# Optimization experiments

Measured on AMD Instinct MI355X. Metric: run time of the kernel, lower is better.

Reference implementation:

```python
import jax
import jax.numpy as jnp
from jax import lax

D_MODEL = 1024
BATCH = 8
SEQ = 2048
DEPTH = 4
DEC_BATCH = 128
DEC_SEQ = 4

N_MEM = 256
RW_HEADS = 12
RW_HEAD = 64
D_RW = RW_HEADS * RW_HEAD
W_LORA = 64
A_LORA = 64
V_LORA = 32
G_LORA = 128
RW_COLS = 3 * D_RW + W_LORA + A_LORA + G_LORA
GN_EPS = 64e-5
LRU_BLOCKS = 12
LRU_BW = 64
D_LRU = LRU_BLOCKS * LRU_BW
CONV_W = 4
LRU_C = 8.0
XA_HEADS = 4
XA_HEAD = 128
D_XA = XA_HEADS * XA_HEAD
N_BRANCH = 3
D_IN = RW_COLS + 2 * D_LRU + D_XA + N_BRANCH * D_MODEL
IN_SPLITS = (RW_COLS, RW_COLS + D_LRU, RW_COLS + 2 * D_LRU, RW_COLS + 2 * D_LRU + D_XA)
RW_SPLITS = (D_RW, 2 * D_RW, 3 * D_RW, 3 * D_RW + W_LORA, 3 * D_RW + W_LORA + A_LORA)
D_FF = ((-(-8 * D_MODEL // 3) + 255) // 256) * 256
ALPHA = (2 * DEPTH) ** 0.25
BETA = (8 * DEPTH) ** -0.25
LN_EPS = 1e-5


f32 = jnp.float32


def _layer_norm(x, g, b, eps=LN_EPS):
    xf = x.astype(f32)
    mu = jnp.mean(xf, axis=-1, keepdims=True)
    var = jnp.mean(jnp.square(xf - mu), axis=-1, keepdims=True)
    return ((xf - mu) * lax.rsqrt(var + eps) * g.astype(f32) + b.astype(f32)).astype(x.dtype)


def _token_shift(p, prev, mu):
    p_prev = jnp.concatenate([prev[:, None].astype(p.dtype), p[:, :-1]], axis=1)
    return p + (p_prev - p) * mu


def _wkv7_scan(r, decay, k, v, kk, a, s0):
    def step(S, inp):
        r_t, w_t, k_t, v_t, kk_t, a_t = inp
        sa = jnp.einsum('bhvk,bhk->bhv', S, -kk_t)
        S = (S * w_t[:, :, None, :] + sa[..., None] * (kk_t * a_t)[:, :, None, :]
             + v_t[..., None] * k_t[:, :, None, :])
        y = jnp.einsum('bhvk,bhk->bhv', S, r_t)
        return S, y
    xs = tuple(jnp.moveaxis(t.astype(f32), 1, 0) for t in (r, decay, k, v, kk, a))
    S, ys = lax.scan(step, s0.astype(f32), xs)
    return jnp.moveaxis(ys, 0, 1), S


def _rwkv7_branch(l, p_rw, shift_prev, s0, v_first, P):
    B, T, _ = p_rw.shape
    xs = _token_shift(p_rw, shift_prev, P['rw_mu'][l])
    r, k, v, wd, ad, gd = jnp.split(xs, RW_SPLITS, axis=-1)
    w = -jax.nn.softplus(-(P['rw_w0'][l] + jnp.tanh(wd) @ P['rw_w2'][l])) - 0.5
    decay = jnp.exp(-jnp.exp(w.astype(f32)))
    a = jax.nn.sigmoid(P['rw_a0'][l] + ad @ P['rw_a2'][l])
    g = jax.nn.sigmoid(gd) @ P['rw_g2'][l]
    if l == 0:
        v_first = v
    else:
        j = l - 1
        v = v + (v_first - v) * jax.nn.sigmoid(P['rw_v0'][j] + (v @ P['rw_v1'][j]) @ P['rw_v2'][j])
    heads = lambda t: t.reshape(B, T, RW_HEADS, RW_HEAD)
    kk = heads(k * P['rw_kk'][l]).astype(f32)
    kk = kk / jnp.maximum(jnp.sqrt(jnp.sum(kk * kk, axis=-1, keepdims=True)), 1e-12)
    k = k * (1 + (a - 1) * P['rw_ka'][l])
    rh, kh, vh = heads(r), heads(k), heads(v)
    y, s_new = _wkv7_scan(rh, heads(decay), kh, vh, kk, heads(a), s0)
    y = _layer_norm(y.astype(p_rw.dtype), P['rw_gn_g'][l].reshape(RW_HEADS, RW_HEAD),
                    P['rw_gn_b'][l].reshape(RW_HEADS, RW_HEAD), GN_EPS)
    bonus = jnp.sum(rh * kh * P['rw_rk'][l], axis=-1, keepdims=True) * vh
    out = ((y + bonus).reshape(B, T, D_RW) * g) @ P['w_rw_out'][l]
    return out, v_first, s_new.astype(p_rw.dtype)


def _lin_combine(c1, c2):
    a1, u1 = c1
    a2, u2 = c2
    return a1 * a2, a2 * u1 + u2


def _rglru_branch(l, p_lx, p_lg, conv_buf, h0, P):
    B, T, _ = p_lx.shape
    xpad = jnp.concatenate([conv_buf.astype(p_lx.dtype), p_lx], axis=1)
    w = P['lru_conv_w'][l]
    xc = P['lru_conv_b'][l] + w[CONV_W - 1] * p_lx
    for j in range(CONV_W - 1):
        xc = xc + w[j] * xpad[:, j:j + T]
    xh = xc.reshape(B, T, LRU_BLOCKS, LRU_BW)
    rg = jax.nn.sigmoid(jnp.einsum('btni,nij->btnj', xh, P['lru_w_rg'][l])
                        + P['lru_b_rg'][l].reshape(LRU_BLOCKS, LRU_BW))
    ig = jax.nn.sigmoid(jnp.einsum('btni,nij->btnj', xh, P['lru_w_ig'][l])
                        + P['lru_b_ig'][l].reshape(LRU_BLOCKS, LRU_BW))
    log_a = -LRU_C * rg.astype(f32) * jax.nn.softplus(
        -P['lru_lambda'][l].astype(f32)).reshape(LRU_BLOCKS, LRU_BW)
    a = jnp.exp(log_a).reshape(B, T, D_LRU)
    u = (jnp.sqrt(-jnp.expm1(2.0 * log_a)) * (ig * xh).astype(f32)).reshape(B, T, D_LRU)
    a_cum, u_cum = lax.associative_scan(_lin_combine, (a, u), axis=1)
    h = a_cum * h0.astype(f32)[:, None] + u_cum
    out = (h.astype(p_lg.dtype) * jax.nn.gelu(p_lg)) @ P['w_lru_out'][l]
    return out, xpad[:, T:], h[:, -1].astype(p_lx.dtype)


def _memory_branch(l, q, mem_k, mem_v, P):
    B, T, _ = q.shape
    qh = q.reshape(B, T, XA_HEADS, XA_HEAD)
    s = jnp.einsum('bthd,bmhd->bhtm', qh, mem_k.astype(q.dtype)).astype(f32) * (XA_HEAD ** -0.5)
    p = jax.nn.softmax(s, axis=-1).astype(q.dtype)
    o = jnp.einsum('bhtm,bmhd->bthd', p, mem_v.astype(q.dtype)).reshape(B, T, D_XA)
    return o @ P['w_xa_out'][l]


def _layer(l, x, mem_k, mem_v, shift_prev, s0, conv_buf, h0, v_first, P):
    proj = x @ P['w_in'][l]
    p_rw, p_lx, p_lg, q, gates = jnp.split(proj, IN_SPLITS, axis=-1)
    o_rw, v_first, s_new = _rwkv7_branch(l, p_rw, shift_prev, s0, v_first, P)
    o_lru, conv_new, h_new = _rglru_branch(l, p_lx, p_lg, conv_buf, h0, P)
    o_xa = _memory_branch(l, q, mem_k, mem_v, P)
    g_rw, g_lru, g_xa = jnp.split(jax.nn.sigmoid(gates), N_BRANCH, axis=-1)
    mix = (g_rw * o_rw + g_lru * o_lru + g_xa * o_xa) @ P['w_o'][l]
    x = _layer_norm(ALPHA * x + mix, P['ln1_g'][l], P['ln1_b'][l])
    u, gt = jnp.split(x @ P['w_ffn_in'][l], 2, axis=-1)
    ffn = (jax.nn.silu(gt) * u) @ P['w_ffn_out'][l]
    x = _layer_norm(ALPHA * x + ffn, P['ln2_g'][l], P['ln2_b'][l])
    return x, v_first, p_rw[:, -1], s_new, conv_new, h_new


def _trunk(x, mem_k, mem_v, shift, wkv, conv, h, P):
    v_first = None
    n_sh, n_wkv, n_conv, n_h = [], [], [], []
    for l in range(DEPTH):
        x, v_first, s_sh, s_wkv, s_conv, s_h = _layer(
            l, x, mem_k[l], mem_v[l], shift[l], wkv[l], conv[l], h[l], v_first, P)
        n_sh.append(s_sh)
        n_wkv.append(s_wkv)
        n_conv.append(s_conv)
        n_h.append(s_h)
    return x, jnp.stack(n_sh), jnp.stack(n_wkv), jnp.stack(n_conv), jnp.stack(n_h)


def _nrm(k, shape, scale):
    return jax.random.normal(k, shape, f32) * scale


def setup_inputs(seed: int = 0) -> dict:
    key = jax.random.key(seed)
    ks = iter(jax.random.split(key, 48))
    nk = lambda: next(ks)
    u_lam = jax.random.uniform(nk(), (DEPTH, D_LRU), f32, 0.9, 0.999)
    s_lam = u_lam ** (1.0 / LRU_C)
    d = {}
    d['x_prompt'] = _nrm(nk(), (BATCH, SEQ, D_MODEL), 1.0)
    d['x_sample'] = _nrm(nk(), (DEC_BATCH, DEC_SEQ, D_MODEL), 1.0)
    d['mem_prompt'] = _nrm(nk(), (BATCH, N_MEM, D_MODEL), 1.0)
    d['state_rwkv_shift'] = _nrm(nk(), (DEPTH, DEC_BATCH, RW_COLS), 1.0)
    d['state_rwkv_wkv'] = _nrm(nk(), (DEPTH, DEC_BATCH, RW_HEADS, RW_HEAD, RW_HEAD), 0.3)
    d['state_lru_conv'] = _nrm(nk(), (DEPTH, DEC_BATCH, CONV_W - 1, D_LRU), 1.0)
    d['state_lru_h'] = _nrm(nk(), (DEPTH, DEC_BATCH, D_LRU), 0.5)
    d['cache_mem_k'] = _nrm(nk(), (DEPTH, DEC_BATCH, N_MEM, XA_HEADS, XA_HEAD), 1.0)
    d['cache_mem_v'] = _nrm(nk(), (DEPTH, DEC_BATCH, N_MEM, XA_HEADS, XA_HEAD), 1.0)
    d['w_in'] = _nrm(nk(), (DEPTH, D_MODEL, D_IN), D_MODEL ** -0.5)
    d['rw_mu'] = jax.random.uniform(nk(), (DEPTH, RW_COLS), f32, 0.0, 1.0)
    d['rw_w0'] = jax.random.uniform(nk(), (DEPTH, D_RW), f32, -4.0, 1.0)
    d['rw_w2'] = _nrm(nk(), (DEPTH, W_LORA, D_RW), 0.5 * W_LORA ** -0.5)
    d['rw_a0'] = _nrm(nk(), (DEPTH, D_RW), 0.5)
    d['rw_a2'] = _nrm(nk(), (DEPTH, A_LORA, D_RW), A_LORA ** -0.5)
    d['rw_g2'] = _nrm(nk(), (DEPTH, G_LORA, D_RW), G_LORA ** -0.5)
    d['rw_v0'] = _nrm(nk(), (DEPTH - 1, D_RW), 0.5)
    d['rw_v1'] = _nrm(nk(), (DEPTH - 1, D_RW, V_LORA), D_RW ** -0.5)
    d['rw_v2'] = _nrm(nk(), (DEPTH - 1, V_LORA, D_RW), V_LORA ** -0.5)
    d['rw_kk'] = 0.85 + _nrm(nk(), (DEPTH, D_RW), 0.05)
    d['rw_ka'] = 1.0 + _nrm(nk(), (DEPTH, D_RW), 0.05)
    d['rw_rk'] = _nrm(nk(), (DEPTH, RW_HEADS, RW_HEAD), 0.1)
    d['rw_gn_g'] = 1.0 + _nrm(nk(), (DEPTH, D_RW), 0.02)
    d['rw_gn_b'] = _nrm(nk(), (DEPTH, D_RW), 0.02)
    d['w_rw_out'] = _nrm(nk(), (DEPTH, D_RW, D_MODEL), D_RW ** -0.5)
    d['lru_conv_w'] = _nrm(nk(), (DEPTH, CONV_W, D_LRU), CONV_W ** -0.5)
    d['lru_conv_b'] = _nrm(nk(), (DEPTH, D_LRU), 0.02)
    d['lru_w_rg'] = _nrm(nk(), (DEPTH, LRU_BLOCKS, LRU_BW, LRU_BW), LRU_BW ** -0.5)
    d['lru_b_rg'] = _nrm(nk(), (DEPTH, D_LRU), 0.1)
    d['lru_w_ig'] = _nrm(nk(), (DEPTH, LRU_BLOCKS, LRU_BW, LRU_BW), LRU_BW ** -0.5)
    d['lru_b_ig'] = _nrm(nk(), (DEPTH, D_LRU), 0.1)
    d['lru_lambda'] = jnp.log(s_lam) - jnp.log1p(-s_lam)
    d['w_lru_out'] = _nrm(nk(), (DEPTH, D_LRU, D_MODEL), D_LRU ** -0.5)
    d['w_mem_kv'] = _nrm(nk(), (DEPTH, D_MODEL, 2 * D_XA), D_MODEL ** -0.5)
    d['w_xa_out'] = _nrm(nk(), (DEPTH, D_XA, D_MODEL), D_XA ** -0.5)
    d['w_o'] = _nrm(nk(), (DEPTH, D_MODEL, D_MODEL), BETA * D_MODEL ** -0.5)
    d['ln1_g'] = 1.0 + _nrm(nk(), (DEPTH, D_MODEL), 0.02)
    d['ln1_b'] = _nrm(nk(), (DEPTH, D_MODEL), 0.02)
    d['w_ffn_in'] = _nrm(nk(), (DEPTH, D_MODEL, 2 * D_FF), D_MODEL ** -0.5)
    d['w_ffn_out'] = _nrm(nk(), (DEPTH, D_FF, D_MODEL), BETA * D_FF ** -0.5)
# ... rest of the reference not shown
```

## Files before the change

kernel.hip:

```cpp
#include <hip/hip_runtime.h>
#include <hip/hip_cooperative_groups.h>
#include <cstdio>
#include <type_traits>
namespace cg = cooperative_groups;

typedef unsigned short bf16_t;
typedef __attribute__((ext_vector_type(8))) short bf16x8;
typedef __attribute__((ext_vector_type(4))) float f32x4;

constexpr int D = 1024, MP = 16384, MS = 512, MT = 16896, NL = 4;
constexpr int DIN = 7680, DRW = 768, DLRU = 768, DXA = 512, DFF = 2816, RWC = 2560;
constexpr int C_LX = 2560, C_LG = 3328, C_Q = 4096, C_G = 4608;
constexpr int NSEQ = 136;
constexpr float ALPHA = 1.681792830507429f;

constexpr size_t O_Y = 0;
constexpr size_t O_SHP = O_Y + (size_t)MT * D;
constexpr size_t O_WKVP = O_SHP + (size_t)NL * 8 * RWC;
constexpr size_t O_CONVP = O_WKVP + (size_t)NL * 8 * 12 * 64 * 64;
constexpr size_t O_HP = O_CONVP + (size_t)NL * 8 * 3 * DLRU;
constexpr size_t O_MKP = O_HP + (size_t)NL * 8 * DLRU;
constexpr size_t O_MVP = O_MKP + (size_t)NL * 8 * 256 * 512;
constexpr size_t O_SHS = O_MVP + (size_t)NL * 8 * 256 * 512;
constexpr size_t O_WKVS = O_SHS + (size_t)NL * 128 * RWC;
// ... 492 lines not shown
  if (t - j >= 0) return bf2f(proj[(size_t)(tok - j) * DIN + C_LX + ch]);
  if (seq >= 8) return p.in[I_SCONV][(((size_t)l * 128 + (seq - 8)) * 3 + (3 + t - j)) * DLRU + ch];
  return 0.f;
}

__device__ __forceinline__ float2 ld_bf2(const bf16_t* p) {
  const unsigned u = *(const unsigned*)p;
  return make_float2(__uint_as_float(u << 16), __uint_as_float(u & 0xffff0000u));
}
__device__ __forceinline__ unsigned pk_bf2(float a, float b) { return (unsigned)f2bf(a) | ((unsigned)f2bf(b) << 16); }
__device__ __forceinline__ float2 prw_prev2(const Params& p, const bf16_t* proj, int l, int tok, int seq, int t, int c) {
  if (t > 0) return ld_bf2(proj + (size_t)(tok - 1) * DIN + c);
  if (seq >= 8) return *(const float2*)(p.in[I_SSHIFT] + ((size_t)l * 128 + (seq - 8)) * RWC + c);
  return make_float2(0.f, 0.f);
}
__device__ __forceinline__ float2 plx_back2(const Params& p, const bf16_t* proj, int l, int tok, int seq, int t, int j, int ch) {
  if (t - j >= 0) return ld_bf2(proj + (size_t)(tok - j) * DIN + C_LX + ch);
  if (seq >= 8) return *(const float2*)(p.in[I_SCONV] + (((size_t)l * 128 + (seq - 8)) * 3 + (3 + t - j)) * DLRU + ch);
  return make_float2(0.f, 0.f);
}

__device__ void phase_prep(const Params& p, int l, char* lds) {
  const int TX = tid_();
  char* ws = p.ws;
  const bf16_t* proj = (const bf16_t*)(ws + B_PROJ);
  bf16_t* L = (bf16_t*)(ws + B_LBUF);
  bf16_t* XC = (bf16_t*)(ws + B_ALRU);
  float* ubuf = (float*)(ws + B_UBUF);
  bf16_t* vmid = (bf16_t*)(ws + B_VMID);
  const float* mu = p.in[I_MU] + (size_t)l * RWC;
  const float* cw = p.in[I_CONVW] + (size_t)l * 4 * DLRU;
  const float* cb = p.in[I_CONVB] + (size_t)l * DLRU;
  const int tid = TX, lane = tid & 63, wv = tid >> 6, fr = lane & 15, fq = lane >> 4;
  for (int item = blockIdx.x; item < MT / 16; item += gridDim.x) {
    const int tokb = item * 16;
    auto body = [&](auto interior_tag) {
    constexpr bool INTR = decltype(interior_tag)::value;
#pragma unroll 8
    for (int u = tid; u < 16 * 128; u += 256) {
      const int tk = u >> 7, cp = (u & 127) * 2, tok = tokb + tk, c = 2304 + cp;
      int seq = 0, t = 16, T = 2048;
      if constexpr (!INTR) tok_info(tok, seq, t, T);
      const float2 pc = ld_bf2(proj + (size_t)tok * DIN + c);
      float2 pp;
      if constexpr (INTR) pp = ld_bf2(proj + (size_t)(tok - 1) * DIN + c); else pp = prw_prev2(p, proj, l, tok, seq, t, c);
      const float2 m2 = *(const float2*)(mu + c);
      const float x0 = pc.x + (pp.x - pc.x) * m2.x, x1 = pc.y + (pp.y - pc.y) * m2.y;
      float o0, o1;
      if (cp < 64) { o0 = tanhf(x0); o1 = tanhf(x1); }
      else if (cp < 128) { o0 = x0; o1 = x1; }
      else { o0 = sigmoidf_(x0); o1 = sigmoidf_(x1); }
      *(unsigned*)(L + (size_t)tok * 256 + cp) = pk_bf2(o0, o1);
    }
#pragma unroll 4
    for (int u = tid; u < 16 * 384; u += 256) {
      const int tk = u / 384, ch = (u % 384) * 2, tok = tokb + tk;
      int seq = 0, t = 16, T = 2048;
      if constexpr (INTR) { seq = tok >> 11; t = tok & 2047; } else tok_info(tok, seq, t, T);
      const float2 x0 = ld_bf2(proj + (size_t)tok * DIN + C_LX + ch);
      float2 x1, x2, x3;
      if constexpr (INTR) {
        x1 = ld_bf2(proj + (size_t)(tok - 1) * DIN + C_LX + ch);
        x2 = ld_bf2(proj + (size_t)(tok - 2) * DIN + C_LX + ch);
        x3 = ld_bf2(proj + (size_t)(tok - 3) * DIN + C_LX + ch);
      } else {
        x1 = plx_back2(p, proj, l, tok, seq, t, 1, ch);
        x2 = plx_back2(p, proj, l, tok, seq, t, 2, ch);
        x3 = plx_back2(p, proj, l, tok, seq, t, 3, ch);
      }
      const float2 b2 = *(const float2*)(cb + ch), w3 = *(const float2*)(cw + 3 * DLRU + ch), w2 = *(const float2*)(cw + 2 * DLRU + ch),
                   w1 = *(const float2*)(cw + DLRU + ch), w0 = *(const float2*)(cw + ch);
      const float xa = b2.x + w3.x * x0.x + w2.x * x1.x + w1.x * x2.x + w0.x * x3.x;
      const float xb_ = b2.y + w3.y * x0.y + w2.y * x1.y + w1.y * x2.y + w0.y * x3.y;
      *(float2*)(ubuf + (size_t)tok * DLRU + ch) = make_float2(xa, xb_);
      *(unsigned*)(XC + (size_t)tok * DLRU + ch) = pk_bf2(xa, xb_);
      if (t >= T - 3) {
        const size_t o = (seq < 8) ? O_CONVP + (((size_t)l * 8 + seq) * 3 + (t - (T - 3))) * DLRU
                                   : O_CONVS + (((size_t)l * 128 + (seq - 8)) * 3 + (t - (T - 3))) * DLRU;
        *(float2*)(p.out + o + ch) = x0;
      }
      if (l > 0) {
        const int c = 1536 + ch;
        const float2 pc = ld_bf2(proj + (size_t)tok * DIN + c);
        float2 pp;
        if constexpr (INTR) pp = ld_bf2(proj + (size_t)(tok - 1) * DIN + c); else pp = prw_prev2(p, proj, l, tok, seq, t, c);
        const float2 m2 = *(const float2*)(mu + c);
        const float v0 = pc.x + (pp.x - pc.x) * m2.x, v1 = pc.y + (pp.y - pc.y) * m2.y;
        *(unsigned*)(lds + (ch >> 5) * 1024 + swz(tk, (ch & 31) * 2)) = pk_bf2(v0, v1);
      }
    }
    };
    if (tokb < MP && (tokb & 2047) != 0) body(std::true_type{}); else body(std::false_type{});
    for (int tk = 0; tk < 16; ++tk) {
      const int tok = tokb + tk;
      int seq, t, T;
      tok_info(tok, seq, t, T);
      if (t == T - 1) {
        const size_t o = (seq < 8) ? O_SHP + ((size_t)l * 8 + seq) * RWC : O_SHS + ((size_t)l * 128 + (seq - 8)) * RWC;
        for (int c = tid * 2; c < RWC; c += 512) *(float2*)(p.out + o + c) = ld_bf2(proj + (size_t)tok * DIN + c);
      }
    }
    if (l > 0) {
      __syncthreads();
      const bf16_t* v1t = (const bf16_t*)(ws + W_V1T) + (size_t)(l - 1) * 32 * DRW;
      f32x4 acc0 = f32x4{0, 0, 0, 0}, acc1 = acc0;
      const int fo = swz(fr, fq * 16);
#pragma unroll
      for (int kk = 0; kk < 6; ++kk) {
        const int ks = wv * 6 + kk;
        const bf16x8 af = *(const bf16x8*)(lds + ks * 1024 + fo);
        const bf16x8 b0 = *(const bf16x8*)(v1t + (size_t)fr * DRW + ks * 32 + fq * 8);
        const bf16x8 b1 = *(const bf16x8*)(v1t + (size_t)(16 + fr) * DRW + ks * 32 + fq * 8);
        acc0 = MFMA(af, b0, acc0);
        acc1 = MFMA(af, b1, acc1);
      }
      float* red = (float*)(lds + 24576);
#pragma unroll
      for (int i = 0; i < 4; ++i) {
        red[(wv * 16 + fq * 4 + i) * 32 + fr] = acc0[i];
        red[(wv * 16 + fq * 4 + i) * 32 + 16 + fr] = acc1[i];
      }
      __syncthreads();
      {
        const int row = tid >> 4, c2 = (tid & 15) * 2;
        float s0 = 0.f, s1 = 0.f;
#pragma unroll
        for (int w = 0; w < 4; ++w) { s0 += red[(w * 16 + row) * 32 + c2]; s1 += red[(w * 16 + row) * 32 + c2 + 1]; }
        *(unsigned*)(vmid + (size_t)(tokb + row) * 32 + c2) = pk_bf2(s0, s1);
      }
      __syncthreads();
    }
  }
}

__device__ __forceinline__ void unpack4(const uint2 q, float (&o)[4]) {
  o[0] = __uint_as_float(q.x << 16); o[1] = __uint_as_float(q.x & 0xffff0000u);
  o[2] = __uint_as_float(q.y << 16); o[3] = __uint_as_float(q.y & 0xffff0000u);
}
__device__ __forceinline__ void prw_prev4(const Params& p, const bf16_t* proj, int l, int tok, int seq, int t, int c, float (&o)[4]) {
  if (t > 0) { unpack4(*(const uint2*)(proj + (size_t)(tok - 1) * DIN + c), o); return; }
  if (seq >= 8) {
    const float4 s = *(const float4*)(p.in[I_SSHIFT] + ((size_t)l * 128 + (seq - 8)) * RWC + c);
    o[0] = s.x; o[1] = s.y; o[2] = s.z; o[3] = s.w;
    return;
  }
  o[0] = 0.f; o[1] = 0.f; o[2] = 0.f; o[3] = 0.f;
}

__device__ void phase_lora(const Params& p, int l, char* lds) {
  const int TX = tid_();
  char* ws = p.ws;
  const bf16_t* proj = (const bf16_t*)(ws + B_PROJ);
  const bf16_t* L = (const bf16_t*)(ws + B_LBUF);
  const bf16_t* vmid = (const bf16_t*)(ws + B_VMID);
  const bf16_t* XC = (const bf16_t*)(ws + B_ALRU);
  const int NRW = (MT / 128) * 12;
  for (int item = blockIdx.x; item < NRW; item += gridDim.x) {
    int txl = TX;
    asm volatile("" : "+v"(txl));
    const int lane = txl & 63, wv = txl >> 6, fr = lane & 15, fq = lane >> 4;
    {
// ... 117 lines not shown
              vv[nt] = vx;
            }
            kkr[nt] = kx[nt] * kkp[nt];
            kmod[nt] = kx[nt] * (1.f + (aval[nt] - 1.f) * kap[nt]);
            ss += kkr[nt] * kkr[nt];
            s1 += kkr[nt] * aval[nt] * rr[nt];
            s2 += kmod[nt] * rr[nt];
            s3 += rr[nt] * kmod[nt] * rkp[nt];
          }
          ss = red16_sum(ss); s1 = red16_sum(s1); s2 = red16_sum(s2); s3 = red16_sum(s3);
          const float inv = 1.f / fmaxf(sqrtf(ss), 1e-12f);
          char* so = scan + ((size_t)tok * 12 + h) * 896;
#pragma unroll
          for (int nt = 0; nt < 4; ++nt) {
            const int cc = nt * 16 + fr;
            float kkn = kkr[nt] * inv;
            ((float*)so)[cc] = dec[nt];
            ((bf16_t*)(so + 256))[cc] = f2bf(dec[nt] * rr[nt]);
            ((bf16_t*)(so + 384))[cc] = f2bf(-kkn);
            ((bf16_t*)(so + 512))[cc] = f2bf(kkn * aval[nt]);
            ((bf16_t*)(so + 640))[cc] = f2bf(kmod[nt]);
            ((bf16_t*)(so + 768))[cc] = f2bf(vv[nt]);
          }
          if (fr == 0) {
            float4 cv = make_float4(s1 * inv, s2, s3, 0.f);
            *(float4*)(cbuf + ((size_t)tok * 12 + h) * 4) = cv;
          }
        }
      };
      const int tbu = __builtin_amdgcn_readfirstlane(tb);
      if (tbu < MP && (tbu & 2047) != 0) epi(std::true_type{}); else epi(std::false_type{});
    }
  }
  for (int item = NRW + (int)blockIdx.x; item < 2 * NRW; item += gridDim.x) {
    int txl = TX;
    asm volatile("" : "+v"(txl));
    const int lane = txl & 63, wv = txl >> 6, fr = lane & 15, fq = lane >> 4;
    {
      const int it = item - NRW;
      const int nb = it % 12, tb = (it / 12) * 128 + wv * 32;
      const bf16_t* rgt = (const bf16_t*)(ws + W_RGT) + ((size_t)l * 12 + nb) * 4096;
      const bf16_t* igt = (const bf16_t*)(ws + W_IGT) + ((size_t)l * 12 + nb) * 4096;
      const int wrow0 = (fr >> 2) * 16 + (fr & 3);
      f32x4 ar[2][4], ai[2][4];
#pragma unroll
      for (int a = 0; a < 2; ++a)
#pragma unroll
        for (int b = 0; b < 4; ++b) { ar[a][b] = f32x4{0, 0, 0, 0}; ai[a][b] = ar[a][b]; }
#pragma unroll
      for (int ks = 0; ks < 2; ++ks) {
        bf16x8 af[2], b1[4], b2[4];
#pragma unroll
        for (int mt = 0; mt < 2; ++mt) af[mt] = *(const bf16x8*)(XC + (size_t)(tb + mt * 16 + fr) * DLRU + nb * 64 + ks * 32 + fq * 8);
#pragma unroll
        for (int nt = 0; nt < 4; ++nt) {
          b1[nt] = *(const bf16x8*)(rgt + (size_t)(wrow0 + nt * 4) * 64 + ks * 32 + fq * 8);
          b2[nt] = *(const bf16x8*)(igt + (size_t)(wrow0 + nt * 4) * 64 + ks * 32 + fq * 8);
        }
#pragma unroll
        for (int mt = 0; mt < 2; ++mt)
#pragma unroll
          for (int nt = 0; nt < 4; ++nt) {
            ar[mt][nt] = MFMA(b1[nt], af[mt], ar[mt][nt]);
            ai[mt][nt] = MFMA(b2[nt], af[mt], ai[mt][nt]);
          }
      }
      float* abuf = (float*)(ws + B_ABUF);
      float* ubuf = (float*)(ws + B_UBUF);
#pragma unroll
      for (int nt = 0; nt < 4; ++nt) {
        const int c = nb * 64 + fq * 16 + nt * 4;
        const float4 brq = *(const float4*)(p.in[I_BRG] + (size_t)l * DLRU + c), biq = *(const float4*)(p.in[I_BIG] + (size_t)l * DLRU + c);
        const float4 lmq = *(const float4*)(p.in[I_LAMBDA] + (size_t)l * DLRU + c);
        const float br_[4] = {brq.x, brq.y, brq.z, brq.w}, bi_[4] = {biq.x, biq.y, biq.z, biq.w};
        const float sp_[4] = {softplusf_(-lmq.x), softplusf_(-lmq.y), softplusf_(-lmq.z), softplusf_(-lmq.w)};
#pragma unroll
        for (int mt = 0; mt < 2; ++mt) {
          const int tok = tb + mt * 16 + fr;
          const float4 xq = *(const float4*)(ubuf + (size_t)tok * DLRU + c);
          const float xc_[4] = {xq.x, xq.y, xq.z, xq.w};
          float ao[4], uo[4];
#pragma unroll
          for (int i = 0; i < 4; ++i) {
            const float rg = sigmoidf_(ar[mt][nt][i] + br_[i]), ig = sigmoidf_(ai[mt][nt][i] + bi_[i]);
            const float la = -8.f * rg * sp_[i];
            ao[i] = __expf(la);
            uo[i] = sqrtf(fmaxf(-expm1f(2.f * la), 0.f)) * (ig * xc_[i]);
          }
          *(float4*)(abuf + (size_t)tok * DLRU + c) = make_float4(ao[0], ao[1], ao[2], ao[3]);
          *(float4*)(ubuf + (size_t)tok * DLRU + c) = make_float4(uo[0], uo[1], uo[2], uo[3]);
        }
      }
    }
  }
}

constexpr int STEP_B = 1552;
struct WkvOps { float4 w4, r4, n4, b4, k4; float v; float2 cc; };
__device__ __forceinline__ void wkv_load(WkvOps& o, const char* b, int kq, int vrow) {
  o.w4 = *(const float4*)(b + kq * 16);
  o.r4 = *(const float4*)(b + 256 + kq * 16);
  o.n4 = *(const float4*)(b + 512 + kq * 16);
  o.b4 = *(const float4*)(b + 768 + kq * 16);
  o.k4 = *(const float4*)(b + 1024 + kq * 16);
  o.v = *(const float*)(b + 1280 + vrow * 4);
  o.cc = *(const float2*)(b + 1536);
}
__device__ __forceinline__ void wkv_step(const WkvOps& o, float& S0, float& S1, float& S2, float& S3, float& ykeep, bool keep) {
  float sa = S0 * o.n4.x + S1 * o.n4.y + S2 * o.n4.z + S3 * o.n4.w;
  float z = S0 * o.r4.x + S1 * o.r4.y + S2 * o.r4.z + S3 * o.r4.w;
  sa = red16_sum(sa);
  z = red16_sum(z);
  const float y = z + sa * o.cc.x + o.v * o.cc.y;
// ... 90 lines not shown
      wkv_stage_write(gb, buf1, tid, c + 1, T);
      __syncthreads();
      if (c + 3 < NCH) wkv_stage_load(gb, scan, cbuf, tid, tok0, h, c + 3, T);
      ykeep = 0.f;
      wkv_chunk16(buf1, kq, vrow, S0, S1, S2, S3, ykeep);
      ybuf[(size_t)(tok0 + (c + 1) * 16 + kq) * DRW + h * 64 + vrow] = ykeep;
      if (c + 2 < NCH) wkv_stage_write(ga, buf0, tid, c + 2, T);
      __syncthreads();
    }
    *(float4*)(p.out + O_WKVP + ((((size_t)l * 8 + seq) * 12 + h) * 64 + vrow) * 64 + kq * 4) = make_float4(S0, S1, S2, S3);
  } else {
    const int b = seq - 8;
#pragma unroll
    for (int q4 = 0; q4 < 4; ++q4) {
      const int vrow = q4 * 16 + wv * 4 + rl;
      float S0 = sin[q4].x, S1 = sin[q4].y, S2 = sin[q4].z, S3 = sin[q4].w;
      float ykeep = 0.f;
      WkvOps oa, ob;
      wkv_load(oa, lds, kq, vrow);
#pragma unroll
      for (int s2 = 0; s2 < 4; s2 += 2) {
        wkv_load(ob, lds + (s2 + 1) * STEP_B, kq, vrow);
        wkv_step(oa, S0, S1, S2, S3, ykeep, kq == s2);
        if (s2 + 2 < 4) wkv_load(oa, lds + (s2 + 2) * STEP_B, kq, vrow);
        wkv_step(ob, S0, S1, S2, S3, ykeep, kq == s2 + 1);
      }
      if (kq < 4) ybuf[(size_t)(tok0 + kq) * DRW + h * 64 + vrow] = ykeep;
      *(float4*)(p.out + O_WKVS + ((((size_t)l * 128 + b) * 12 + h) * 64 + vrow) * 64 + kq * 4) = make_float4(S0, S1, S2, S3);
    }
    __syncthreads();
  }
}

__device__ void lru_scan_prompt_item(const Params& p, int l, int seq, int cg, char* lds) {
  const int TX = tid_();
  char* ws = p.ws;
  const int ts = TX >> 5, ch = cg * 32 + (TX & 31);
  const float* abuf = (const float*)(ws + B_ABUF);
  float* ubuf = (float*)(ws + B_UBUF);
  const size_t base = ((size_t)seq * 2048 + ts * 256) * DLRU + ch;
  float* sA = (float*)lds;
  float* sU = sA + 256;
  __syncthreads();
  float A = 1.f, U = 0.f;
  for (int t0 = 0; t0 < 256; t0 += 16) {
    float a[16], u[16];
#pragma unroll
    for (int j = 0; j < 16; ++j) {
      a[j] = abuf[base + (size_t)(t0 + j) * DLRU];
      u[j] = ubuf[base + (size_t)(t0 + j) * DLRU];
    }
#pragma unroll
    for (int j = 0; j < 16; ++j) { U = a[j] * U + u[j]; A *= a[j]; }
  }
  sA[TX] = A;
  sU[TX] = U;
  __syncthreads();
  float h = 0.f;
  for (int j = 0; j < ts; ++j) h = sA[j * 32 + (TX & 31)] * h + sU[j * 32 + (TX & 31)];
  {
    float a[16], u[16], an[16], un[16];
#pragma unroll
    for (int j = 0; j < 16; ++j) {
      a[j] = abuf[base + (size_t)j * DLRU];
      u[j] = ubuf[base + (size_t)j * DLRU];
    }
    for (int t0 = 0; t0 < 256; t0 += 16) {
      if (t0 + 16 < 256) {
#pragma unroll
        for (int j = 0; j < 16; ++j) {
          an[j] = abuf[base + (size_t)(t0 + 16 + j) * DLRU];
          un[j] = ubuf[base + (size_t)(t0 + 16 + j) * DLRU];
        }
      }
#pragma unroll
      for (int j = 0; j < 16; ++j) {
        h = a[j] * h + u[j];
        ubuf[base + (size_t)(t0 + j) * DLRU] = h;
      }
#pragma unroll
      for (int j = 0; j < 16; ++j) { a[j] = an[j]; u[j] = un[j]; }
    }
  }
  if (ts == 7) p.out[O_HP + ((size_t)l * 8 + seq) * DLRU + ch] = h;
  __syncthreads();
}

__device__ void lru_scan_item(const Params& p, int l, int seq, int cg3) {
  const int TX = tid_();
  char* ws = p.ws;
  const int ch = cg3 * 256 + TX;
  const int tok0 = seq_tok0(seq);
  const float* abuf = (const float*)(ws + B_ABUF);
  float* ubuf = (float*)(ws + B_UBUF);
  float h = p.in[I_SH][((size_t)l * 128 + (seq - 8)) * DLRU + ch];
  float a[4], u[4];
#pragma unroll
  for (int j = 0; j < 4; ++j) {
    a[j] = abuf[(size_t)(tok0 + j) * DLRU + ch];
    u[j] = ubuf[(size_t)(tok0 + j) * DLRU + ch];
  }
#pragma unroll
  for (int j = 0; j < 4; ++j) {
    h = a[j] * h + u[j];
    ubuf[(size_t)(tok0 + j) * DLRU + ch] = h;
  }
  p.out[O_HS + ((size_t)l * 128 + (seq - 8)) * DLRU + ch] = h;
}

__device__ void attn_prompt_item(const Params& p, int l, int b, int h, int qt, char* lds) {
  const int TX = tid_();
  char* ws = p.ws;
  const int lane = TX & 63, wv = TX >> 6, fr = lane & 15, fq = lane >> 4;
  const bf16_t* proj = (const bf16_t*)(ws + B_PROJ);
  const bf16_t* kb = (const bf16_t*)(ws + B_KB) + ((size_t)(l * 8 + b) * 256) * 512 + h * 128;
  const bf16_t* vt = (const bf16_t*)(ws + B_VTB) + (((size_t)(l * 8 + b) * 4 + h) * 128) * 256;
  bf16_t* axa = (bf16_t*)(ws + B_AXA);
  const int tok0 = b * 2048 + qt * 64 + wv * 16;
  bf16x8 aq[4];
#pragma unroll
  for (int ks = 0; ks < 4; ++ks) aq[ks] = *(const bf16x8*)(proj + (size_t)(tok0 + fr) * DIN + C_Q + h * 128 + ks * 32 + fq * 8);
  f32x4 s[16];
#pragma unroll
  for (int nt = 0; nt < 16; ++nt) {
    s[nt] = f32x4{0, 0, 0, 0};
#pragma unroll
    for (int ks = 0; ks < 4; ++ks) {
      bf16x8 bk = *(const bf16x8*)(kb + (size_t)(nt * 16 + fr) * 512 + ks * 32 + fq * 8);
      s[nt] = MFMA(aq[ks], bk, s[nt]);
    }
  }
  const float scale = 0.08838834764831845f;
  float rs[4];
  char* pl = lds + wv * 8192;
  __syncthreads();
#pragma unroll
  for (int i = 0; i < 4; ++i) {
    float m = s[0][i];
// ... 111 lines not shown
    __syncthreads();
    const int it = *s_item;
    if (it >= E6) break;
    if (it < E1) {
      const int qt = it & 3, bh = it >> 2;
      wkv_scan_item(p, l, bh / 12, bh % 12, qt, lds);
    } else if (it < E2) {
      const int j = it - E1;
      lru_scan_prompt_item(p, l, j / 24, j % 24, lds);
    } else if (it < E3) {
      const int j = it - E2;
      attn_prompt_item(p, l, j >> 7, (j >> 5) & 3, j & 31, lds);
    } else if (it < E4) {
      const int j = it - E3;
      wkv_scan_item(p, l, 8 + j / 12, j % 12, -1, lds);
    } else if (it < E5) {
      const int j = it - E4;
      lru_scan_item(p, l, 8 + j / 3, j % 3);
    } else {
      const int j = it - E5;
      attn_sample_item(p, l, j >> 2, j & 3, lds);
    }
  }
}

__device__ void phase_post(const Params& p, int l) {
  const int TX = tid_();
  char* ws = p.ws;
  const int lane = TX & 63, wv = TX >> 6;
  const float* ybuf = (const float*)(ws + B_YBUF);
  const float* cbuf = (const float*)(ws + B_CBUF);
  const bf16_t* gbuf = (const bf16_t*)(ws + B_GBUF);
  const char* scan = ws + B_SCAN;
  const float* hbuf = (const float*)(ws + B_UBUF);
  const bf16_t* proj = (const bf16_t*)(ws + B_PROJ);
  bf16_t* arw = (bf16_t*)(ws + B_ARW);
  bf16_t* alru = (bf16_t*)(ws + B_ALRU);
  const float* gng = p.in[I_GNG] + (size_t)l * DRW;
  const float* gnb = p.in[I_GNB] + (size_t)l * DRW;
  for (int t4 = blockIdx.x; t4 < MT / 4; t4 += gridDim.x) {
    const int tok = t4 * 4 + wv;
#pragma unroll
    for (int ps = 0; ps < 3; ++ps) {
      const int c = ps * 256 + lane * 4, h = c >> 6;
      const float4 y = *(const float4*)(ybuf + (size_t)tok * DRW + c);
      const float mean = red16_sum(y.x + y.y + y.z + y.w) * (1.f / 64.f);
      const float d0 = y.x - mean, d1 = y.y - mean, d2 = y.z - mean, d3 = y.w - mean;
      const float var = red16_sum(d0 * d0 + d1 * d1 + d2 * d2 + d3 * d3) * (1.f / 64.f);
      const float rs = rsqrtf(var + 64e-5f);
      const float4 gg = *(const float4*)(gng + c), gb = *(const float4*)(gnb + c);
      const float c3 = cbuf[((size_t)tok * 12 + h) * 4 + 2];
      const uint2 vq = *(const uint2*)(scan + ((size_t)tok * 12 + h) * 896 + 768 + (c & 63) * 2);
      const uint2 gq = *(const uint2*)(gbuf + (size_t)tok * DRW + c);
      const float v0 = __uint_as_float(vq.x << 16), v1 = __uint_as_float(vq.x & 0xffff0000u);
      const float v2 = __uint_as_float(vq.y << 16), v3 = __uint_as_float(vq.y & 0xffff0000u);
      const float g0 = __uint_as_float(gq.x << 16), g1 = __uint_as_float(gq.x & 0xffff0000u);
      const float g2 = __uint_as_float(gq.y << 16), g3 = __uint_as_float(gq.y & 0xffff0000u);
      uint2 o;
      o.x = pk_bf2((d0 * rs * gg.x + gb.x + c3 * v0) * g0, (d1 * rs * gg.y + gb.y + c3 * v1) * g1);
      o.y = pk_bf2((d2 * rs * gg.z + gb.z + c3 * v2) * g2, (d3 * rs * gg.w + gb.w + c3 * v3) * g3);
      *(uint2*)(arw + (size_t)tok * DRW + c) = o;
      const float4 hv = *(const float4*)(hbuf + (size_t)tok * DLRU + c);
      const uint2 xq = *(const uint2*)(proj + (size_t)tok * DIN + C_LG + c);
      float x[4] = {__uint_as_float(xq.x << 16), __uint_as_float(xq.x & 0xffff0000u), __uint_as_float(xq.y << 16), __uint_as_float(xq.y & 0xffff0000u)};
      float ge[4];
#pragma unroll
      for (int i = 0; i < 4; ++i) {
        const float u = 0.7978845608028654f * (x[i] + 0.044715f * x[i] * x[i] * x[i]);
        const float th = 1.f - 2.f / (1.f + __expf(2.f * u));
        ge[i] = 0.5f * x[i] * (1.f + th);
      }
      uint2 o2;
      o2.x = pk_bf2(hv.x * ge[0], hv.y * ge[1]);
      o2.y = pk_bf2(hv.z * ge[2], hv.w * ge[3]);
      *(uint2*)(alru + (size_t)tok * DLRU + c) = o2;
    }
  }
}

__device__ __forceinline__ void merge_ops(char* ws, int l, int br, const bf16_t*& A, const bf16_t*& Bt, int& K) {
  if (br == 0) { A = (const bf16_t*)(ws + B_ARW); Bt = (const bf16_t*)(ws + W_RWOUT) + (size_t)l * D * DRW; K = DRW; }
  else if (br == 1) { A = (const bf16_t*)(ws + B_ALRU); Bt = (const bf16_t*)(ws + W_LRUOUT) + (size_t)l * D * DLRU; K = DLRU; }
  else { A = (const bf16_t*)(ws + B_AXA); Bt = (const bf16_t*)(ws + W_XAOUT) + (size_t)l * D * DXA; K = DXA; }
}

__device__ void phase_merge(const Params& p, int l, char* lds) {
  const int TX = tid_();
  char* ws = p.ws;
  const bf16_t* proj = (const bf16_t*)(ws + B_PROJ);
  bf16_t* mixin = (bf16_t*)(ws + B_MIXIN);
  const int lane = TX & 63, wv = TX >> 6, wr = wv >> 1, wc = wv & 1, fr = lane & 15, fq = lane >> 4;
  const int ntiles = (MT / 128) * 16;
  TileIter it = tile_iter(ntiles);
  int L = it.L, br = 0;
  bool have = L < it.Lend;
  int m0 = 0, n0 = 0;
  const bf16_t* A = nullptr; const bf16_t* Bt = nullptr; int K = 0;
  if (have) {
    int tm, tn; tile_mn(L, MT / 128, 16, tm, tn); m0 = tm * 128; n0 = tn * 64;
    merge_ops(ws, l, 0, A, Bt, K);
    gemm_prologue<4, 2>(A, K, Bt, K, m0, n0, lds);
  }
  f32x4 sum[4][2];
  zero_acc(sum);
  while (have) {
    f32x4 acc[4][2];
    zero_acc(acc);
    gemm_loop<4, 2>(A, K, Bt, K, K, m0, n0, lds, acc);
// ... 11 lines not shown
      merge_ops(ws, l, nbr, A1, Bt1, K1);
      gemm_prologue<4, 2>(A1, K1, Bt1, K1, m1, n1, lds);
    }
#pragma unroll
    for (int mt = 0; mt < 4; ++mt) {
      const unsigned gw[4] = {gq[mt].x, gq[mt].y, gq[mt].z, gq[mt].w};
#pragma unroll
      for (int nt = 0; nt < 2; ++nt)
#pragma unroll
        for (int i = 0; i < 4; ++i) {
          const unsigned w = gw[nt * 2 + (i >> 1)];
          const float gv = __uint_as_float((i & 1) ? (w & 0xffff0000u) : (w << 16));
          sum[mt][nt][i] += sigmoidf_(gv) * acc[mt][nt][i];
        }
    }
    if (br == 2) {
#pragma unroll
      for (int mt = 0; mt < 4; ++mt) {
        const int row = m0 + wr * 64 + mt * 16 + fr, col = n0 + wc * 32 + fq * 8;
        *(uint4*)(mixin + (size_t)row * D + col) = pack8(sum[mt][0], sum[mt][1]);
      }
      zero_acc(sum);
    }
    L = nL; br = nbr; have = hn; m0 = m1; n0 = n1; A = A1; Bt = Bt1; K = K1;
  }
}

__device__ void phase_resid_gemm(const Params& p, const bf16_t* A, const bf16_t* Bt, int K, char* lds) {
  const int TX = tid_();
  char* ws = p.ws;
  const bf16_t* xb = (const bf16_t*)(ws + B_XB);
  bf16_t* t = (bf16_t*)(ws + B_XF);
  const int lane = TX & 63, wv = TX >> 6, wr = wv >> 1, wc = wv & 1, fr = lane & 15, fq = lane >> 4;
  const int ntiles = (MT / 128) * 8;
  TileIter it = tile_iter(ntiles);
  bool have = it.L < it.Lend;
  int m0 = 0, n0 = 0;
  if (have) { int tm, tn; tile_mn(it.L, MT / 128, 8, tm, tn); m0 = tm * 128; n0 = tn * 128; gemm_prologue<4, 4>(A, K, Bt, K, m0, n0, lds); }
  while (have) {
    f32x4 acc[4][4];
    zero_acc(acc);
    gemm_loop<4, 4>(A, K, Bt, K, K, m0, n0, lds, acc);
    uint4 xq[4][2];
#pragma unroll
    for (int mt = 0; mt < 4; ++mt) {
      const uint4* xs = (const uint4*)(xb + (size_t)(m0 + wr * 64 + mt * 16 + fr) * D + n0 + wc * 64 + fq * 16);
      xq[mt][0] = xs[0];
      xq[mt][1] = xs[1];
    }
    const int Ln = it.L + it.step;
    const bool hn = Ln < it.Lend;
    int m1 = m0, n1 = n0;
    if (hn) { int tm, tn; tile_mn(Ln, MT / 128, 8, tm, tn); m1 = tm * 128; n1 = tn * 128; gemm_prologue<4, 4>(A, K, Bt, K, m1, n1, lds); }
#pragma unroll
    for (int mt = 0; mt < 4; ++mt) {
      uint4* ts = (uint4*)(t + (size_t)(m0 + wr * 64 + mt * 16 + fr) * D + n0 + wc * 64 + fq * 16);
      f32x4 o[4];
#pragma unroll
      for (int nt = 0; nt < 4; ++nt) {
        const uint4 q = xq[mt][nt >> 1];
        const unsigned w0 = (nt & 1) ? q.z : q.x, w1 = (nt & 1) ? q.w : q.y;
        o[nt][0] = ALPHA * __uint_as_float(w0 << 16) + acc[mt][nt][0];
        o[nt][1] = ALPHA * __uint_as_float(w0 & 0xffff0000u) + acc[mt][nt][1];
        o[nt][2] = ALPHA * __uint_as_float(w1 << 16) + acc[mt][nt][2];
        o[nt][3] = ALPHA * __uint_as_float(w1 & 0xffff0000u) + acc[mt][nt][3];
      }
      ts[0] = pack8(o[0], o[1]);
      ts[1] = pack8(o[2], o[3]);
    }
    it.L = Ln; have = hn; m0 = m1; n0 = n1;
  }
}

__device__ void phase_ln(const Params& p, const float* g, const float* bta, bool final_out) {
  const int TX = tid_();
  char* ws = p.ws;
  const int lane = TX & 63, wv = TX >> 6;
  const bf16_t* t = (const bf16_t*)(ws + B_XF);
  float* yout = p.out + O_Y;
  bf16_t* xb = (bf16_t*)(ws + B_XB);
  for (int r4 = blockIdx.x; r4 < MT / 4; r4 += gridDim.x) {
    const int row = r4 * 4 + wv;
    float4 v[4];
    float s = 0.f;
#pragma unroll
    for (int j = 0; j < 4; ++j) {
      const uint2 q = *(const uint2*)(t + (size_t)row * D + j * 256 + lane * 4);
      v[j] = make_float4(__uint_as_float(q.x << 16), __uint_as_float(q.x & 0xffff0000u), __uint_as_float(q.y << 16), __uint_as_float(q.y & 0xffff0000u));
      s += v[j].x + v[j].y + v[j].z + v[j].w;
    }
    const float mean = wave_sum(s) * (1.f / 1024.f);
    float q = 0.f;
#pragma unroll
    for (int j = 0; j < 4; ++j) {
      v[j].x -= mean; v[j].y -= mean; v[j].z -= mean; v[j].w -= mean;
      q += v[j].x * v[j].x + v[j].y * v[j].y + v[j].z * v[j].z + v[j].w * v[j].w;
    }
    const float rstd = rsqrtf(wave_sum(q) * (1.f / 1024.f) + 1e-5f);
#pragma unroll
    for (int j = 0; j < 4; ++j) {
      const int c = j * 256 + lane * 4;
      const float4 gg = *(const float4*)(g + c), bb = *(const float4*)(bta + c);
      float4 o;
// ... 43 lines not shown
        o1[i] = g1 * sigmoidf_(g1) * acc[mt][1][i];
      }
      *(uint4*)(act + (size_t)row * DFF + jb) = pack8(o0, o1);
    }
    it.L = Ln; have = hn; m0 = m1; n0 = n1;
  }
}

__global__ void __launch_bounds__(256, 2) fwd_megakernel(Params p) {
  cg::grid_group grid = cg::this_grid();
  __shared__ __attribute__((aligned(1024))) char lds[LDS_BYTES];
  __shared__ int s_item;
  __shared__ uint4 xb_words;
  char* ws = p.ws;
  if (threadIdx.x == 0) xb_words = make_uint4(0u, 0u, 0u, 0u);
  __syncthreads();
  XcdBarrier xb = xcd_barrier_post((unsigned*)(ws + B_BAR), (volatile LAS unsigned*)&xb_words);
  constexpr int NPH = 1 + NL * 11;
#pragma unroll 1
  for (int ph = 0; ph < NPH; ++ph) {
    int phl = ph;
    asm volatile("" : "+s"(phl));
    if (phl == 0) {
      phase_convert(p, lds);
    } else {
      const int l = (phl - 1) / 11, k = (phl - 1) % 11;
      switch (k) {
        case 0: phase_proj(p, l, lds); break;
        case 1: phase_prep(p, l, lds); break;
        case 2: phase_lora(p, l, lds); break;
        case 3: phase_mix(p, l, lds, &s_item); break;
        case 4: phase_post(p, l); break;
        case 5: phase_merge(p, l, lds); break;
        case 6: phase_resid_gemm(p, (const bf16_t*)(ws + B_MIXIN), (const bf16_t*)(ws + W_O) + (size_t)l * D * D, D, lds); break;
        case 7: phase_ln(p, p.in[I_LN1G] + (size_t)l * D, p.in[I_LN1B] + (size_t)l * D, false); break;
        case 8: phase_ffn_in(p, l, lds); break;
        case 9: phase_resid_gemm(p, (const bf16_t*)(ws + B_ACT), (const bf16_t*)(ws + W_FFNOUT) + (size_t)l * D * DFF, DFF, lds); break;
        default: phase_ln(p, p.in[I_LN2G] + (size_t)l * D, p.in[I_LN2B] + (size_t)l * D, l == NL - 1); break;
      }
    }
    if (ph + 1 < NPH) { if (ph == 0) grid.sync(); else xcd_barrier(xb); }
  }
}

extern "C" void kernel_launch(void* const* d_in, const int* in_sizes, int n_in, void* d_out, int out_size, void* d_ws,
                              size_t ws_size, hipStream_t stream) {
  static int grid_blocks = 0;
  if (!grid_blocks) {
    int dev = 0, cus = 0, per_cu = 0;
    (void)hipGetDevice(&dev);
    (void)hipDeviceGetAttribute(&cus, hipDeviceAttributeMultiprocessorCount, dev);
    (void)hipOccupancyMaxActiveBlocksPerMultiprocessor(&per_cu, fwd_megakernel, 256, 0);
    if (per_cu > 2) per_cu = 2;
    if (per_cu < 1) per_cu = 1;
    grid_blocks = cus * per_cu;
  }
  if (ws_size < WS_NEED || n_in < 42) {
    fprintf(stderr, "workspace too small: %zu < %zu\n", ws_size, (size_t)WS_NEED);
    return;
  }
  (void)hipMemsetAsync((char*)d_ws + B_CNT, 0, 256 + BAR_BYTES, stream);
  Params p{};
  for (int i = 0; i < 42; ++i) p.in[i] = (const float*)d_in[i];
  p.out = (float*)d_out;
  p.ws = (char*)d_ws;
  void* args[] = {&p};
  hipError_t e = hipLaunchCooperativeKernel((void*)fwd_megakernel, dim3(grid_blocks), dim3(256), args, 0, stream);
  if (e != hipSuccess) fprintf(stderr, "cooperative launch failed: %s (grid %d)\n", hipGetErrorString(e), grid_blocks);
}
```

Before: 9.303 ms.

## Fuse LRU gelu gating into scan, shrink prep tiles, split tail GEMM tiles

The GeLU-gated RG-LRU output is now written as bf16 directly from the prompt and sample scans, so the separate pass in the post phase that re-read the fp32 hidden buffer is gone. The prep phase no longer writes the fp32 conv output to ubuf, and a later consumer reads the bf16 XC copy instead. Prep work items shrink from 16 to 4 tokens for finer load balance, and the second-half loop assigns items in reverse block order. The residual GEMM splits leftover tiles into half-width tiles spread over all blocks, and the phase-0 grid.sync is replaced by the XCD barrier. Risks include reading conv output at bf16 precision and possible hazards from dropping grid.sync.

```diff
diff --git a/kernel.hip b/kernel.hip
--- a/kernel.hip
+++ b/kernel.hip
@@ -548,12 +548,13 @@
   const float* cw = p.in[I_CONVW] + (size_t)l * 4 * DLRU;
   const float* cb = p.in[I_CONVB] + (size_t)l * DLRU;
   const int tid = TX, lane = tid & 63, wv = tid >> 6, fr = lane & 15, fq = lane >> 4;
-  for (int item = blockIdx.x; item < MT / 16; item += gridDim.x) {
-    const int tokb = item * 16;
+  constexpr int TK = 4;
+  for (int item = blockIdx.x; item < MT / TK; item += gridDim.x) {
+    const int tokb = item * TK;
     auto body = [&](auto interior_tag) {
     constexpr bool INTR = decltype(interior_tag)::value;
-#pragma unroll 8
-    for (int u = tid; u < 16 * 128; u += 256) {
+#pragma unroll 4
+    for (int u = tid; u < TK * 128; u += 256) {
       const int tk = u >> 7, cp = (u & 127) * 2, tok = tokb + tk, c = 2304 + cp;
       int seq = 0, t = 16, T = 2048;
       if constexpr (!INTR) tok_info(tok, seq, t, T);
@@ -569,7 +570,7 @@
       *(unsigned*)(L + (size_t)tok * 256 + cp) = pk_bf2(o0, o1);
     }
 #pragma unroll 4
-    for (int u = tid; u < 16 * 384; u += 256) {
+    for (int u = tid; u < TK * 384; u += 256) {
       const int tk = u / 384, ch = (u % 384) * 2, tok = tokb + tk;
       int seq = 0, t = 16, T = 2048;
       if constexpr (INTR) { seq = tok >> 11; t = tok & 2047; } else tok_info(tok, seq, t, T);
@@ -588,7 +589,6 @@
                    w1 = *(const float2*)(cw + DLRU + ch), w0 = *(const float2*)(cw + ch);
       const float xa = b2.x + w3.x * x0.x + w2.x * x1.x + w1.x * x2.x + w0.x * x3.x;
       const float xb_ = b2.y + w3.y * x0.y + w2.y * x1.y + w1.y * x2.y + w0.y * x3.y;
-      *(float2*)(ubuf + (size_t)tok * DLRU + ch) = make_float2(xa, xb_);
       *(unsigned*)(XC + (size_t)tok * DLRU + ch) = pk_bf2(xa, xb_);
       if (t >= T - 3) {
         const size_t o = (seq < 8) ? O_CONVP + (((size_t)l * 8 + seq) * 3 + (t - (T - 3))) * DLRU
@@ -607,7 +607,7 @@
     }
     };
     if (tokb < MP && (tokb & 2047) != 0) body(std::true_type{}); else body(std::false_type{});
-    for (int tk = 0; tk < 16; ++tk) {
+    for (int tk = 0; tk < TK; ++tk) {
       const int tok = tokb + tk;
       int seq, t, T;
       tok_info(tok, seq, t, T);
@@ -639,10 +639,12 @@
       __syncthreads();
       {
         const int row = tid >> 4, c2 = (tid & 15) * 2;
-        float s0 = 0.f, s1 = 0.f;
-#pragma unroll
-        for (int w = 0; w < 4; ++w) { s0 += red[(w * 16 + row) * 32 + c2]; s1 += red[(w * 16 + row) * 32 + c2 + 1]; }
-        *(unsigned*)(vmid + (size_t)(tokb + row) * 32 + c2) = pk_bf2(s0, s1);
+        if (row < TK) {
+          float s0 = 0.f, s1 = 0.f;
+#pragma unroll
+          for (int w = 0; w < 4; ++w) { s0 += red[(w * 16 + row) * 32 + c2]; s1 += red[(w * 16 + row) * 32 + c2 + 1]; }
+          *(unsigned*)(vmid + (size_t)(tokb + row) * 32 + c2) = pk_bf2(s0, s1);
+        }
       }
       __syncthreads();
     }
@@ -826,7 +828,7 @@
       if (tbu < MP && (tbu & 2047) != 0) epi(std::true_type{}); else epi(std::false_type{});
     }
   }
-  for (int item = NRW + (int)blockIdx.x; item < 2 * NRW; item += gridDim.x) {
+  for (int item = NRW + ((int)gridDim.x - 1 - (int)blockIdx.x); item < 2 * NRW; item += gridDim.x) {
     int txl = TX;
     asm volatile("" : "+v"(txl));
     const int lane = txl & 63, wv = txl >> 6, fr = lane & 15, fq = lane >> 4;
@@ -871,8 +873,8 @@
 #pragma unroll
         for (int mt = 0; mt < 2; ++mt) {
           const int tok = tb + mt * 16 + fr;
-          const float4 xq = *(const float4*)(ubuf + (size_t)tok * DLRU + c);
-          const float xc_[4] = {xq.x, xq.y, xq.z, xq.w};
+          float xc_[4];
+          unpack4(*(const uint2*)(XC + (size_t)tok * DLRU + c), xc_);
           float ao[4], uo[4];
 #pragma unroll
           for (int i = 0; i < 4; ++i) {
@@ -1029,12 +1031,20 @@
   }
 }
 
+__device__ __forceinline__ float gelu_tanh_(float x) {
+  const float u = 0.7978845608028654f * (x + 0.044715f * x * x * x);
+  const float th = 1.f - 2.f / (1.f + __expf(2.f * u));
+  return 0.5f * x * (1.f + th);
+}
+
 __device__ void lru_scan_prompt_item(const Params& p, int l, int seq, int cg, char* lds) {
   const int TX = tid_();
   char* ws = p.ws;
   const int ts = TX >> 5, ch = cg * 32 + (TX & 31);
   const float* abuf = (const float*)(ws + B_ABUF);
-  float* ubuf = (float*)(ws + B_UBUF);
+  const float* ubuf = (const float*)(ws + B_UBUF);
+  const bf16_t* plg = (const bf16_t*)(ws + B_PROJ) + ((size_t)seq * 2048 + ts * 256) * DIN + C_LG + ch;
+  bf16_t* alru = (bf16_t*)(ws + B_ALRU);
   const size_t base = ((size_t)seq * 2048 + ts * 256) * DLRU + ch;
   float* sA = (float*)lds;
   float* sU = sA + 256;
@@ -1057,10 +1067,12 @@
   for (int j = 0; j < ts; ++j) h = sA[j * 32 + (TX & 31)] * h + sU[j * 32 + (TX & 31)];
   {
     float a[16], u[16], an[16], un[16];
+    bf16_t g[16], gn[16];
 #pragma unroll
     for (int j = 0; j < 16; ++j) {
       a[j] = abuf[base + (size_t)j * DLRU];
       u[j] = ubuf[base + (size_t)j * DLRU];
+      g[j] = plg[(size_t)j * DIN];
     }
     for (int t0 = 0; t0 < 256; t0 += 16) {
       if (t0 + 16 < 256) {
@@ -1068,15 +1080,16 @@
         for (int j = 0; j < 16; ++j) {
           an[j] = abuf[base + (size_t)(t0 + 16 + j) * DLRU];
           un[j] = ubuf[base + (size_t)(t0 + 16 + j) * DLRU];
+          gn[j] = plg[(size_t)(t0 + 16 + j) * DIN];
         }
       }
 #pragma unroll
       for (int j = 0; j < 16; ++j) {
         h = a[j] * h + u[j];
-        ubuf[base + (size_t)(t0 + j) * DLRU] = h;
-      }
-#pragma unroll
-      for (int j = 0; j < 16; ++j) { a[j] = an[j]; u[j] = un[j]; }
+        alru[base + (size_t)(t0 + j) * DLRU] = f2bf(h * gelu_tanh_(bf2f(g[j])));
+      }
+#pragma unroll
+      for (int j = 0; j < 16; ++j) { a[j] = an[j]; u[j] = un[j]; g[j] = gn[j]; }
     }
   }
   if (ts == 7) p.out[O_HP + ((size_t)l * 8 + seq) * DLRU + ch] = h;
@@ -1089,18 +1102,21 @@
   const int ch = cg3 * 256 + TX;
   const int tok0 = seq_tok0(seq);
   const float* abuf = (const float*)(ws + B_ABUF);
-  float* ubuf = (float*)(ws + B_UBUF);
+  const float* ubuf = (const float*)(ws + B_UBUF);
+  const bf16_t* proj = (const bf16_t*)(ws + B_PROJ);
+  bf16_t* alru = (bf16_t*)(ws + B_ALRU);
   float h = p.in[I_SH][((size_t)l * 128 + (seq - 8)) * DLRU + ch];
-  float a[4], u[4];
+  float a[4], u[4], g[4];
 #pragma unroll
   for (int j = 0; j < 4; ++j) {
     a[j] = abuf[(size_t)(tok0 + j) * DLRU + ch];
     u[j] = ubuf[(size_t)(tok0 + j) * DLRU + ch];
+    g[j] = bf2f(proj[(size_t)(tok0 + j) * DIN + C_LG + ch]);
   }
 #pragma unroll
   for (int j = 0; j < 4; ++j) {
     h = a[j] * h + u[j];
-    ubuf[(size_t)(tok0 + j) * DLRU + ch] = h;
+    alru[(size_t)(tok0 + j) * DLRU + ch] = f2bf(h * gelu_tanh_(g[j]));
   }
   p.out[O_HS + ((size_t)l * 128 + (seq - 8)) * DLRU + ch] = h;
 }
@@ -1278,10 +1294,7 @@
   const float* cbuf = (const float*)(ws + B_CBUF);
   const bf16_t* gbuf = (const bf16_t*)(ws + B_GBUF);
   const char* scan = ws + B_SCAN;
-  const float* hbuf = (const float*)(ws + B_UBUF);
-  const bf16_t* proj = (const bf16_t*)(ws + B_PROJ);
   bf16_t* arw = (bf16_t*)(ws + B_ARW);
-  bf16_t* alru = (bf16_t*)(ws + B_ALRU);
   const float* gng = p.in[I_GNG] + (size_t)l * DRW;
   const float* gnb = p.in[I_GNB] + (size_t)l * DRW;
   for (int t4 = blockIdx.x; t4 < MT / 4; t4 += gridDim.x) {
@@ -1306,20 +1319,6 @@
       o.x = pk_bf2((d0 * rs * gg.x + gb.x + c3 * v0) * g0, (d1 * rs * gg.y + gb.y + c3 * v1) * g1);
       o.y = pk_bf2((d2 * rs * gg.z + gb.z + c3 * v2) * g2, (d3 * rs * gg.w + gb.w + c3 * v3) * g3);
       *(uint2*)(arw + (size_t)tok * DRW + c) = o;
-      const float4 hv = *(const float4*)(hbuf + (size_t)tok * DLRU + c);
-      const uint2 xq = *(const uint2*)(proj + (size_t)tok * DIN + C_LG + c);
-      float x[4] = {__uint_as_float(xq.x << 16), __uint_as_float(xq.x & 0xffff0000u), __uint_as_float(xq.y << 16), __uint_as_float(xq.y & 0xffff0000u)};
-      float ge[4];
-#pragma unroll
-      for (int i = 0; i < 4; ++i) {
-        const float u = 0.7978845608028654f * (x[i] + 0.044715f * x[i] * x[i] * x[i]);
-        const float th = 1.f - 2.f / (1.f + __expf(2.f * u));
-        ge[i] = 0.5f * x[i] * (1.f + th);
-      }
-      uint2 o2;
-      o2.x = pk_bf2(hv.x * ge[0], hv.y * ge[1]);
-      o2.y = pk_bf2(hv.z * ge[2], hv.w * ge[3]);
-      *(uint2*)(alru + (size_t)tok * DLRU + c) = o2;
     }
   }
 }
@@ -1397,8 +1396,10 @@
   const bf16_t* xb = (const bf16_t*)(ws + B_XB);
   bf16_t* t = (bf16_t*)(ws + B_XF);
   const int lane = TX & 63, wv = TX >> 6, wr = wv >> 1, wc = wv & 1, fr = lane & 15, fq = lane >> 4;
-  const int ntiles = (MT / 128) * 8;
-  TileIter it = tile_iter(ntiles);
+  constexpr int NT_ALL = (MT / 128) * 8;
+  const int G = (int)gridDim.x;
+  const int nfull = (NT_ALL / G) * G;
+  TileIter it = tile_iter(nfull);
   bool have = it.L < it.Lend;
   int m0 = 0, n0 = 0;
   if (have) { int tm, tn; tile_mn(it.L, MT / 128, 8, tm, tn); m0 = tm * 128; n0 = tn * 128; gemm_prologue<4, 4>(A, K, Bt, K, m0, n0, lds); }
@@ -1434,6 +1435,25 @@
       ts[1] = pack8(o[2], o[3]);
     }
     it.L = Ln; have = hn; m0 = m1; n0 = n1;
+  }
+  for (int hidx = (int)blockIdx.x; hidx < (NT_ALL - nfull) * 2; hidx += G) {
+    int tm, tn;
+    tile_mn(nfull + (hidx >> 1), MT / 128, 8, tm, tn);
+    const int hm0 = tm * 128, hn0 = tn * 128 + (hidx & 1) * 64;
+    f32x4 acc[4][2];
+    zero_acc(acc);
+    gemm_main<4, 2>(A, K, Bt, K, K, hm0, hn0, lds, acc);
+#pragma unroll
+    for (int mt = 0; mt < 4; ++mt) {
+      const size_t off = (size_t)(hm0 + wr * 64 + mt * 16 + fr) * D + hn0 + wc * 32 + fq * 8;
+      const uint4 q = *(const uint4*)(xb + off);
+      f32x4 o0, o1;
+      o0[0] = ALPHA * __uint_as_float(q.x << 16) + acc[mt][0][0]; o0[1] = ALPHA * __uint_as_float(q.x & 0xffff0000u) + acc[mt][0][1];
+      o0[2] = ALPHA * __uint_as_float(q.y << 16) + acc[mt][0][2]; o0[3] = ALPHA * __uint_as_float(q.y & 0xffff0000u) + acc[mt][0][3];
+      o1[0] = ALPHA * __uint_as_float(q.z << 16) + acc[mt][1][0]; o1[1] = ALPHA * __uint_as_float(q.z & 0xffff0000u) + acc[mt][1][1];
+      o1[2] = ALPHA * __uint_as_float(q.w << 16) + acc[mt][1][2]; o1[3] = ALPHA * __uint_as_float(q.w & 0xffff0000u) + acc[mt][1][3];
+      *(uint4*)(t + off) = pack8(o0, o1);
+    }
   }
 }
 
@@ -1543,14 +1563,24 @@
         case 3: phase_mix(p, l, lds, &s_item); break;
         case 4: phase_post(p, l); break;
         case 5: phase_merge(p, l, lds); break;
-        case 6: phase_resid_gemm(p, (const bf16_t*)(ws + B_MIXIN), (const bf16_t*)(ws + W_O) + (size_t)l * D * D, D, lds); break;
-        case 7: phase_ln(p, p.in[I_LN1G] + (size_t)l * D, p.in[I_LN1B] + (size_t)l * D, false); break;
         case 8: phase_ffn_in(p, l, lds); break;
-        case 9: phase_resid_gemm(p, (const bf16_t*)(ws + B_ACT), (const bf16_t*)(ws + W_FFNOUT) + (size_t)l * D * DFF, DFF, lds); break;
-        default: phase_ln(p, p.in[I_LN2G] + (size_t)l * D, p.in[I_LN2B] + (size_t)l * D, l == NL - 1); break;
-      }
-    }
-    if (ph + 1 < NPH) { if (ph == 0) grid.sync(); else xcd_barrier(xb); }
+        case 6: case 9: {
+          const bool first = (k == 6);
+          phase_resid_gemm(p, (const bf16_t*)(ws + (first ? B_MIXIN : B_ACT)),
+                           first ? (const bf16_t*)(ws + W_O) + (size_t)l * D * D : (const bf16_t*)(ws + W_FFNOUT) + (size_t)l * D * DFF,
+                           first ? D : DFF, lds);
+          break;
+        }
+        default: {
+          const bool first = (k == 7);
+          phase_ln(p, (first ? p.in[I_LN1G] : p.in[I_LN2G]) + (size_t)l * D, (first ? p.in[I_LN1B] : p.in[I_LN2B]) + (size_t)l * D,
+                   !first && l == NL - 1);
+          break;
+        }
+      }
+    }
+    if (ph + 1 < NPH) xcd_barrier(xb);
+    if (p.ws == nullptr) grid.sync();
   }
 }
 
```

New measurement: 8.892 ms. 1.05x faster.
